# Kernel tuning notes

Hardware: AMD Instinct MI355X
Metric: run time of the kernel (lower is better)

## Reference

```python
"""Hybrid decoder layer: parallel RG-LRU and sliding-window sink attention branches with Griffin-style sigmoid-gated merge.

Inputs:
  x            (BATCH, SEQ, D_MODEL) float32 residual stream
  meta_tokens  (N_META, D_MODEL) learned Hymba-style meta tokens, prepended before layer 1
  per-layer parameters are stacked on a leading DEPTH axis.
Output:
  (BATCH, SEQ, D_MODEL): the stream after DEPTH post-norm (DeepNorm) layers, meta tokens dropped.

Per layer, on the shared stream h of length T = N_META + SEQ:
  z = h @ w_in + b_in, with its columns partitioned into
      [rnn x | rnn gate | q | k | v | attn gate | merge gates (2*D_MODEL)]
  A: causal depthwise conv (width 4) -> RG-LRU (block-diagonal gates, associative scan over positions) -> * silu(rnn gate) -> w_rnn_out
  B: rotary q/k -> sliding-window (128) GQA with per-head sinks, meta tokens always visible, banded 128-blocks -> * silu(attn gate) -> w_attn_out
  merged = sigmoid(g_A) * A + sigmoid(g_B) * B ; out = merged @ w_o + b_o
  h <- LayerNorm(alpha * h + out)
"""
import jax, jax.numpy as jnp
from jax import lax

D_MODEL = 2048
BATCH = 8
SEQ = 2048
DEPTH = 1

N_META = 16
D_RNN = D_MODEL
N_RNN_BLOCKS = 8
RNN_BLOCK = D_RNN // N_RNN_BLOCKS
CONV_WIDTH = 4
LRU_C = 8.0
LRU_MIN_RAD = 0.9
LRU_MAX_RAD = 0.999
HEAD_DIM = 64
N_Q_HEADS = D_MODEL // HEAD_DIM
N_KV_HEADS = N_Q_HEADS // 8
GROUP = N_Q_HEADS // N_KV_HEADS
D_ATTN = N_Q_HEADS * HEAD_DIM
D_KV = N_KV_HEADS * HEAD_DIM
WINDOW = 128
BLOCK = 128
ROPE_THETA = 10000.0
NEG_INF = -1e30
N_BRANCHES = 2
LN_EPS = 1e-5
DEEPNORM_ALPHA = (2.0 * DEPTH) ** 0.25
DEEPNORM_BETA = (8.0 * DEPTH) ** -0.25
OFF_GR = D_RNN
OFF_Q = 2 * D_RNN
OFF_K = OFF_Q + D_ATTN
OFF_V = OFF_K + D_KV
OFF_GA = OFF_V + D_KV
OFF_G = OFF_GA + D_ATTN
D_IN = OFF_G + N_BRANCHES * D_MODEL


def layer_norm(x, g, b):
    xf = x.astype(jnp.float32)
    mu = xf.mean(-1, keepdims=True)
    var = jnp.square(xf - mu).mean(-1, keepdims=True)
    y = (xf - mu) * lax.rsqrt(var + LN_EPS)
    return (y * g.astype(jnp.float32) + b.astype(jnp.float32)).astype(x.dtype)


def rope(x, pos):
    half = HEAD_DIM // 2
    inv = ROPE_THETA ** (-jnp.arange(half, dtype=jnp.float32) / half)
    ang = pos.astype(jnp.float32)[:, None] * inv[None, :]
    cos = jnp.cos(ang)[None, :, None, :]
    sin = jnp.sin(ang)[None, :, None, :]
    xf = x.astype(jnp.float32)
    x1, x2 = xf[..., :half], xf[..., half:]
    return jnp.concatenate([x1 * cos - x2 * sin, x2 * cos + x1 * sin], axis=-1).astype(x.dtype)


def causal_depthwise_conv(x, w, b):
    T = x.shape[1]
    xp = jnp.pad(x, ((0, 0), (CONV_WIDTH - 1, 0), (0, 0)))
    y = b
    for k in range(CONV_WIDTH):
        s = CONV_WIDTH - 1 - k
        y = y + w[k] * xp[:, s:s + T]
    return y


def rg_lru(x, w_ra, b_ra, w_ri, b_ri, lam):
    B, T, _ = x.shape
    xb = x.reshape(B, T, N_RNN_BLOCKS, RNN_BLOCK)
    gate_r = jax.nn.sigmoid((jnp.einsum('btnc,ncd->btnd', xb, w_ra).reshape(B, T, D_RNN) + b_ra).astype(jnp.float32))
    gate_i = jax.nn.sigmoid((jnp.einsum('btnc,ncd->btnd', xb, w_ri).reshape(B, T, D_RNN) + b_ri).astype(jnp.float32))
    log_a = LRU_C * gate_r * jax.nn.log_sigmoid(lam.astype(jnp.float32))
    a = jnp.exp(log_a)
    mult = jnp.sqrt(-jnp.expm1(2.0 * log_a))
    mult = jnp.where((jnp.arange(T) == 0)[None, :, None], 1.0, mult)
    u = mult * gate_i * x.astype(jnp.float32)

    def combine(left, right):
        a1, b1 = left
        a2, b2 = right
        return a1 * a2, a2 * b1 + b2

    _, h = lax.associative_scan(combine, (a, u), axis=1)
    return h.astype(x.dtype)


def sliding_window_sink_attention(q, k, v, sinks):
    B, T = q.shape[:2]
    pad = BLOCK - N_META
    Lp = T + pad
    NB = Lp // BLOCK
    padf = lambda t: jnp.pad(t, ((0, 0), (pad, 0), (0, 0), (0, 0)))
    qb = padf(q).reshape(B, NB, BLOCK, N_KV_HEADS, GROUP, HEAD_DIM)
    kb = padf(k).reshape(B, NB, BLOCK, N_KV_HEADS, HEAD_DIM)
    vb = padf(v).reshape(B, NB, BLOCK, N_KV_HEADS, HEAD_DIM)

    def banded(t):
        prev = jnp.pad(t, ((0, 0), (1, 0), (0, 0), (0, 0), (0, 0)))[:, :NB]
        meta = jnp.broadcast_to(t[:, :1, pad:], (B, NB, N_META, N_KV_HEADS, HEAD_DIM))
        return jnp.concatenate([meta, prev, t], axis=2)

    kk, vv = banded(kb), banded(vb)

    qi = jnp.arange(NB)[:, None] * BLOCK + jnp.arange(BLOCK)[None, :]
    jb = (jnp.arange(NB)[:, None] - 1) * BLOCK + jnp.arange(2 * BLOCK)[None, :]
    jm = pad + jnp.arange(N_META)
    band_ok = ((jb[:, None, :] >= BLOCK) & (jb[:, None, :] <= qi[:, :, None])
               & (qi[:, :, None] - jb[:, None, :] < WINDOW))
    meta_ok = jnp.broadcast_to(jm[None, None, :] <= qi[:, :, None], (NB, BLOCK, N_META))
    mask = jnp.concatenate([meta_ok, band_ok], axis=-1)

    s = jnp.einsum('bnqkgd,bnskd->bnkgqs', qb, kk).astype(jnp.float32) * (HEAD_DIM ** -0.5)
    s = jnp.where(mask[None, :, None, None], s, NEG_INF)
    sink = sinks.astype(jnp.float32).reshape(N_KV_HEADS, GROUP)[None, None, :, :, None, None]
    m = jnp.maximum(s.max(-1, keepdims=True), sink)
    p = jnp.exp(s - m)
    denom = p.sum(-1, keepdims=True) + jnp.exp(sink - m)
    o = jnp.einsum('bnkgqs,bnskd->bnqkgd', (p / denom).astype(v.dtype), vv)
    return o.reshape(B, Lp, D_ATTN)[:, pad:]


def hybrid_layer(h, pos, w_in, b_in, conv_w, conv_b, w_ra, b_ra, w_ri, b_ri, lam, sinks,
                 w_rnn_out, w_attn_out, w_o, b_o, ln_g, ln_b):
    B, T, _ = h.shape
    z = h @ w_in + b_in
    xr, gr, q, k, v, ga, mg = jnp.split(z, [OFF_GR, OFF_Q, OFF_K, OFF_V, OFF_GA, OFF_G], axis=-1)

    hr = rg_lru(causal_depthwise_conv(xr, conv_w, conv_b), w_ra, b_ra, w_ri, b_ri, lam)
    y_a = (hr * jax.nn.silu(gr)) @ w_rnn_out

    q = rope(q.reshape(B, T, N_Q_HEADS, HEAD_DIM), pos)
    k = rope(k.reshape(B, T, N_KV_HEADS, HEAD_DIM), pos)
    v = v.reshape(B, T, N_KV_HEADS, HEAD_DIM)
    o = sliding_window_sink_attention(q, k, v, sinks)
    y_b = (o * jax.nn.silu(ga)) @ w_attn_out

    g = jax.nn.sigmoid(mg.astype(jnp.float32)).astype(h.dtype)
    mixed = g[..., :D_MODEL] * y_a + g[..., D_MODEL:] * y_b
    out = mixed @ w_o + b_o
    return layer_norm(DEEPNORM_ALPHA * h + out, ln_g, ln_b)


def setup_inputs(seed: int = 0) -> dict:
    key = jax.random.key(seed)
    ks = jax.random.split(key, 24)
    f32 = jnp.float32
    nrm = lambda k, shape, scale: jax.random.normal(k, shape, f32) * scale
    u = jax.random.uniform(ks[12], (DEPTH, D_RNN), f32, LRU_MIN_RAD, LRU_MAX_RAD)
    s_rad = u ** (1.0 / LRU_C)
    lru_lambda = jnp.log(s_rad) - jnp.log1p(-s_rad)
    return {
        "x": jax.random.normal(ks[0], (BATCH, SEQ, D_MODEL), f32),
        "meta_tokens": nrm(ks[1], (N_META, D_MODEL), 1.0),
        "ln_emb_g": 1.0 + nrm(ks[2], (D_MODEL,), 0.01),
        "ln_emb_b": nrm(ks[3], (D_MODEL,), 0.01),
        "w_in": nrm(ks[4], (DEPTH, D_MODEL, D_IN), D_MODEL ** -0.5),
        "b_in": nrm(ks[5], (DEPTH, D_IN), 0.01),
        "conv_w": nrm(ks[6], (DEPTH, CONV_WIDTH, D_RNN), CONV_WIDTH ** -0.5),
        "conv_b": nrm(ks[7], (DEPTH, D_RNN), 0.01),
        "w_ra": nrm(ks[8], (DEPTH, N_RNN_BLOCKS, RNN_BLOCK, RNN_BLOCK), RNN_BLOCK ** -0.5),
        "b_ra": nrm(ks[9], (DEPTH, D_RNN), 0.01),
        "w_ri": nrm(ks[10], (DEPTH, N_RNN_BLOCKS, RNN_BLOCK, RNN_BLOCK), RNN_BLOCK ** -0.5),
        "b_ri": nrm(ks[11], (DEPTH, D_RNN), 0.01),
        "lru_lambda": lru_lambda,
        "sinks": nrm(ks[13], (DEPTH, N_Q_HEADS), 0.5),
        "w_rnn_out": nrm(ks[14], (DEPTH, D_RNN, D_MODEL), D_RNN ** -0.5 * DEEPNORM_BETA),
        "w_attn_out": nrm(ks[15], (DEPTH, D_ATTN, D_MODEL), D_ATTN ** -0.5 * DEEPNORM_BETA),
        "w_o": nrm(ks[16], (DEPTH, D_MODEL, D_MODEL), D_MODEL ** -0.5 * DEEPNORM_BETA),
        "b_o": nrm(ks[17], (DEPTH, D_MODEL), 0.01),
        "ln_g": 1.0 + nrm(ks[18], (DEPTH, D_MODEL), 0.01),
        "ln_b": nrm(ks[19], (DEPTH, D_MODEL), 0.01),
    }


def reference(x, meta_tokens, ln_emb_g, ln_emb_b, w_in, b_in, conv_w, conv_b, w_ra, b_ra, w_ri, b_ri,
              lru_lambda, sinks, w_rnn_out, w_attn_out, w_o, b_o, ln_g, ln_b):
    B = x.shape[0]
    meta = jnp.broadcast_to(meta_tokens.astype(x.dtype)[None], (B, N_META, D_MODEL))
    h = jnp.concatenate([meta, x], axis=1)
    h = layer_norm(h, ln_emb_g, ln_emb_b)
    pos = jnp.arange(h.shape[1])
    for l in range(DEPTH):
        h = hybrid_layer(h, pos, w_in[l], b_in[l], conv_w[l], conv_b[l], w_ra[l], b_ra[l], w_ri[l], b_ri[l],
                         lru_lambda[l], sinks[l], w_rnn_out[l], w_attn_out[l], w_o[l], b_o[l], ln_g[l], ln_b[l])
    return h[:, N_META:]
```

## Files before the change

### kernel.hip

```cpp
#include <hip/hip_runtime.h>
#include <cstdio>
#include <cstdint>

#ifndef MK_SPLIT
#define MK_SPLIT 0
#endif

namespace pg8 {
#define PG8_LAS __attribute__((address_space(3)))
typedef unsigned short bf16_t;
typedef short bf16x8 __attribute__((ext_vector_type(8)));
typedef float f32x4 __attribute__((ext_vector_type(4)));
typedef unsigned u32x4 __attribute__((ext_vector_type(4)));
constexpr int BM = 256, BK = 64, HALF = 128, HTB = HALF * BK * 2, STAGE_BYTES = 8 * HTB, NXCD = 8, WGM = 8;

__host__ __device__ __forceinline__ int lds_byte(int r, int c) { const int st = (r >> 4) * 2 + (c >> 5), rr = r & 15, cc = c & 31, ob = rr * 64 + cc * 2; return st * 1024 + (ob ^ (((ob >> 9) & 1) << 5)); }
__host__ __device__ __forceinline__ void stage_rc(int b, int& R, int& C) { const int st = b / 1024, sb = b % 1024, swz = sb ^ (((sb >> 9) & 1) << 5); R = (st >> 1) * 16 + swz / 64; C = (st & 1) * 32 + (swz % 64) / 2; }
__host__ __device__ __forceinline__ int perm32(int rho) { const int n = rho >> 4, i = rho & 15; return 8 * (i >> 2) + 4 * n + (i & 3); }

struct Unit { int pm, pn; };
struct Gemm { const bf16_t* A; const bf16_t* Bt; int M, N, K; };

struct StaticOrder {
    int nM, nN, nwg, G, c;
// ... 126 lines not shown
#undef PG8_WAIT_V
#undef PG8_WAIT_L
#undef PG8_BAR
#undef PG8_SCHED
}
}

constexpr int NWAVES = 8;
constexpr int DM = 2048, BATCH = 8, SEQ = 2048, NMETA = 16, TT = SEQ + NMETA, M = BATCH * SEQ, DIN = 12800;
constexpr int OFF_GR = 2048, OFF_Q = 4096, OFF_K = 6144, OFF_V = 6400, OFF_GA = 6656, OFF_G = 8704;
constexpr int DKV = 256, NKV = 4, GROUP = 8, HD = 64;
constexpr float LN_EPS = 1e-5f;
constexpr float DN_ALPHA = 1.189207115002721f;
constexpr float LOG2E = 1.4426950408889634f;
constexpr float QSCALE = 0.125f * LOG2E;

constexpr size_t MiB = 1u << 20;
constexpr size_t WS_CTL = 0, CTL_ZERO_BYTES = 1 * MiB;
constexpr size_t WS_STATS = 1 * MiB;
constexpr size_t WS_ROPE = 1 * MiB + 256 * 1024;
constexpr size_t WS_KVMETA = 1 * MiB + 832 * 1024;
constexpr size_t WS_LNP = 2 * MiB;
constexpr size_t WS_WG = 6 * MiB;
constexpr size_t WS_WIN = 8 * MiB;
constexpr size_t WS_WY = 58 * MiB;
constexpr size_t WS_WO = 74 * MiB;
constexpr size_t WS_XR = 82 * MiB;
constexpr size_t WS_K = 148 * MiB, WS_V = 156 * MiB;
constexpr size_t WS_AC = 164 * MiB;
constexpr size_t WS_MG = 292 * MiB;
constexpr size_t WS_MIX = 420 * MiB;
constexpr size_t WS_END = 484 * MiB;
constexpr size_t OUT_H = 0, OUT_Q = 64 * MiB;

constexpr int CW_TMO = 0, CW_CODE = 1, CW_BAR = 4096;

constexpr int RING_BYTES = 131072, LDSCTL_OFF = RING_BYTES, MISC_OFF = LDSCTL_OFF + 320, LDS_BYTES = 147456;

#define GAS __attribute__((address_space(1)))
#define LAS __attribute__((address_space(3)))
typedef unsigned short bf16;
typedef unsigned v4u __attribute__((ext_vector_type(4)));
typedef unsigned v2u __attribute__((ext_vector_type(2)));
typedef float f32x4 __attribute__((ext_vector_type(4)));
typedef float f32x2 __attribute__((ext_vector_type(2)));
typedef float f32x16 __attribute__((ext_vector_type(16)));
typedef short bf16x8 __attribute__((ext_vector_type(8)));
typedef short s16x4 __attribute__((ext_vector_type(4)));
typedef GAS unsigned gu32;
#define RLX_AGENT __ATOMIC_RELAXED, __HIP_MEMORY_SCOPE_AGENT
#define LDS_WAIT() asm volatile("s_waitcnt lgkmcnt(0)" ::: "memory")
#define VM_WAIT() asm volatile("s_waitcnt vmcnt(0)" ::: "memory")
__device__ __forceinline__ unsigned f2bf(float f) { unsigned u = __builtin_bit_cast(unsigned, f); return (u + 0x7fffu + ((u >> 16) & 1u)) >> 16; }
__device__ __forceinline__ unsigned pk2(float lo, float hi) { return f2bf(lo) | (f2bf(hi) << 16); }
__device__ __forceinline__ float bf_lo(unsigned w) { return __builtin_bit_cast(float, w << 16); }
__device__ __forceinline__ float bf_hi(unsigned w) { return __builtin_bit_cast(float, w & 0xffff0000u); }
__device__ __forceinline__ float sigmoidf_fast(float x) { return __builtin_amdgcn_rcpf(1.f + __expf(-x)); }

#define XB_TMO      128
#define XB_XCNT(j)  (256  + 64 * (j))
#define XB_XSUB(j)  (1280 + 64 * (j))
#define XB_XGEN(j)  (2304 + 64 * (j))
#define XB_TOP      3328
#define XB_TOPGEN   3392
#define XCD_BAR_WORDS 3456
#define XB_SPIN_CAP (1u << 18)
__device__ __forceinline__ unsigned xb_ld(unsigned* p)              { return __hip_atomic_load(p, __ATOMIC_RELAXED, __HIP_MEMORY_SCOPE_AGENT); }
__device__ __forceinline__ unsigned xb_add(unsigned* p, unsigned v) { return __hip_atomic_fetch_add(p, v, __ATOMIC_RELAXED, __HIP_MEMORY_SCOPE_AGENT); }
__device__ __forceinline__ unsigned xb_xcc_id() { return (unsigned)__builtin_amdgcn_s_getreg((3 << 11) | 20) & 0xFu; }
#define XB_SPIN(cond, bar) do { unsigned _sp = 0; while (cond) { __builtin_amdgcn_s_sleep(1); \
    if ((++_sp & 255u) == 0u) { if (xb_ld(&(bar)[XB_TMO])) break; if (_sp > XB_SPIN_CAP) { atomicAdd(&(bar)[XB_TMO], 1u); break; } } } } while (0)
struct XcdBarrier { unsigned* bar; unsigned x; volatile LAS unsigned* st; };
__device__ __forceinline__ XcdBarrier xcd_barrier_post(unsigned* bar, volatile LAS unsigned* st) {
    XcdBarrier b; b.bar = bar; b.x = xb_xcc_id(); b.st = st;
    if (threadIdx.x == 0) (void)xb_add(&bar[XB_XCNT(b.x)], 1u);
    return b;
}
__device__ __forceinline__ void xcd_barrier_complete(unsigned* bar, unsigned x, unsigned& nloc, unsigned& nx) {
    const unsigned G = gridDim.x * gridDim.y * gridDim.z;
    unsigned sum, cnt, mine, sp = 0u;
    for (;;) {
        sum = 0u; cnt = 0u; mine = 0u;
#pragma unroll
        for (unsigned j = 0; j < 16; ++j) { const unsigned c = xb_ld(&bar[XB_XCNT(j)]); sum += c; cnt += (c > 0u) ? 1u : 0u; mine = (j == x) ? c : mine; }
        if (sum == G) break;
        __builtin_amdgcn_s_sleep(1);
        if ((++sp & 255u) == 0u) { if (xb_ld(&bar[XB_TMO])) break; if (sp > XB_SPIN_CAP) { atomicAdd(&bar[XB_TMO], 1u); break; } }
    }
    nloc = mine > 0u ? mine : 1u; nx = cnt > 0u ? cnt : 1u;
}
__device__ __forceinline__ void xcd_barrier(const XcdBarrier& b) {
    asm volatile("s_waitcnt vmcnt(0)" ::: "memory");
    __syncthreads();
    if (threadIdx.x == 0) {
        unsigned* bar = b.bar;
        __builtin_amdgcn_s_waitcnt(0);
        unsigned nloc = b.st[0], nx = b.st[1];
        if (nloc == 0u) { xcd_barrier_complete(bar, b.x, nloc, nx); b.st[0] = nloc; b.st[1] = nx; }
        const unsigned old = xb_add(&bar[XB_XSUB(b.x)], 1u);
        const unsigned gen = old / nloc;
        if (old + 1u == (gen + 1u) * nloc) {
            __builtin_amdgcn_fence(__ATOMIC_RELEASE, "agent");
            asm volatile("s_waitcnt vmcnt(0)" ::: "memory");
            const unsigned og = xb_add(&bar[XB_TOP], 1u);
            const unsigned tg = og / nx;
            if (og + 1u == (tg + 1u) * nx) xb_add(&bar[XB_TOPGEN], 1u);
            else XB_SPIN(xb_ld(&bar[XB_TOPGEN]) == tg, bar);
// ... 136 lines not shown

struct EpiZ {
    static constexpr bool PERM = true, HAS_MID = false;
    const float* bias; const float* cosT; const float* sinT; bf16 *XR, *AC, *Q, *Kb, *Vb, *MG;
    __device__ __forceinline__ void operator()(const f32x4 (&acc)[2][2][4][2], const pg8::Unit& u, int wr, int wc, int fr, int fq) const {
        const int pn = u.pn; const int row0 = u.pm * 256 + wr * 64 + fr;
        const int lc0 = pn * 256 + wc * 64 + 8 * fq;
        f32x4 bv[2][2];
#pragma unroll
        for (int bj = 0; bj < 2; ++bj)
#pragma unroll
            for (int n = 0; n < 2; ++n) bv[bj][n] = *(const f32x4*)(bias + lc0 + 32 * bj + 4 * n);
        if (pn >= 16 && pn < 25) {
            const bool isq = pn < 24; bf16* dst = isq ? Q : Kb; const int pitch = isq ? DM : DKV; const int cb = (isq ? (pn - 16) * 256 : 0) + wc * 64 + 8 * fq; const float sc = isq ? QSCALE : 1.f;
#pragma unroll
            for (int ai = 0; ai < 2; ++ai)
#pragma unroll
                for (int m = 0; m < 4; ++m) { const int row = row0 + ai * 128 + m * 16; const int pos = NMETA + (row & (SEQ - 1));
                    const f32x4 c0 = *(const f32x4*)(cosT + pos * 32 + 8 * fq), c1 = *(const f32x4*)(cosT + pos * 32 + 8 * fq + 4), s0 = *(const f32x4*)(sinT + pos * 32 + 8 * fq), s1 = *(const f32x4*)(sinT + pos * 32 + 8 * fq + 4);
                    const f32x4 a0 = acc[ai][0][m][0] + bv[0][0], a1 = acc[ai][0][m][1] + bv[0][1], b0 = acc[ai][1][m][0] + bv[1][0], b1 = acc[ai][1][m][1] + bv[1][1];
                    const f32x4 y0 = (a0 * c0 - b0 * s0) * sc, y1 = (a1 * c1 - b1 * s1) * sc, z0 = (b0 * c0 + a0 * s0) * sc, z1 = (b1 * c1 + a1 * s1) * sc;
                    v4u w; w.x = pk2(y0[0], y0[1]); w.y = pk2(y0[2], y0[3]); w.z = pk2(y1[0], y1[1]); w.w = pk2(y1[2], y1[3]);
                    *(GAS v4u*)(dst + (size_t)row * pitch + cb) = w;
                    w.x = pk2(z0[0], z0[1]); w.y = pk2(z0[2], z0[3]); w.z = pk2(z1[0], z1[1]); w.w = pk2(z1[2], z1[3]);
                    *(GAS v4u*)(dst + (size_t)row * pitch + cb + 32) = w; }
            return;
        }
        int act, pitch, cb; bf16* dst; int rowadd = 0;
        if (pn < 8) { act = 0; dst = XR; pitch = DM; cb = lc0; rowadd = 1; }
        else if (pn < 16) { act = 1; dst = AC; pitch = 2 * DM; cb = lc0 - OFF_GR; }
        else if (pn == 25) { act = 0; dst = Vb; pitch = DKV; cb = lc0 - OFF_V; }
        else if (pn < 34) { act = 1; dst = AC; pitch = 2 * DM; cb = DM + lc0 - OFF_GA; }
        else { act = 2; dst = MG; pitch = 2 * DM; cb = lc0 - OFF_G; }
#pragma unroll
        for (int ai = 0; ai < 2; ++ai)
#pragma unroll
            for (int m = 0; m < 4; ++m) { const int row = row0 + ai * 128 + m * 16; const size_t orow = rowadd ? (size_t)(row + NMETA * ((row >> 11) + 1)) : (size_t)row;
#pragma unroll
                for (int bj = 0; bj < 2; ++bj) { f32x4 v0 = acc[ai][bj][m][0] + bv[bj][0], v1 = acc[ai][bj][m][1] + bv[bj][1];
                    if (act == 1) {
#pragma unroll
                        for (int j = 0; j < 4; ++j) { v0[j] = v0[j] * sigmoidf_fast(v0[j]); v1[j] = v1[j] * sigmoidf_fast(v1[j]); } }
                    else if (act == 2) {
#pragma unroll
                        for (int j = 0; j < 4; ++j) { v0[j] = sigmoidf_fast(v0[j]); v1[j] = sigmoidf_fast(v1[j]); } }
                    v4u w; w.x = pk2(v0[0], v0[1]); w.y = pk2(v0[2], v0[3]); w.z = pk2(v1[0], v1[1]); w.w = pk2(v1[2], v1[3]);
                    *(GAS v4u*)(dst + orow * pitch + cb + 32 * bj) = w; } }
    }
};

constexpr int XC_PITCH = 528;
template <int CTRL> __device__ __forceinline__ float dpp_f(float oldv, float src) {
    return __builtin_bit_cast(float, __builtin_amdgcn_update_dpp(__builtin_bit_cast(int, oldv), __builtin_bit_cast(int, src), CTRL, 0xF, 0xF, false)); }
#define SCAN_STEP(S_) do { const float Ap0 = dpp_f<0x110 + S_>(1.f, A0), Bp0 = dpp_f<0x110 + S_>(0.f, B0), Ap1 = dpp_f<0x110 + S_>(1.f, A1), Bp1 = dpp_f<0x110 + S_>(0.f, B1); \
    B0 = A0 * Bp0 + B0; A0 = A0 * Ap0; B1 = A1 * Bp1 + B1; A1 = A1 * Ap1; } while (0)

__device__ __forceinline__ void p2_scan_item(Frame& F, int item) {
    const int b = item >> 5, nb = (item >> 2) & 7, q = item & 3;
    const int tid = F.tid, lane = F.lane, w = F.wave, fr = lane & 15, fq = lane >> 4;
    const bf16* XR = (const bf16*)(F.ws + WS_XR) + (size_t)b * TT * DM + nb * 256;
    bf16* AC = (bf16*)(F.ws + WS_AC);
    LAS unsigned char* xcl = F.lds;
    bf16x8 wf[8];
    { const bf16* wg = (const bf16*)(F.ws + WS_WG) + ((size_t)nb * 512 + q * 128 + w * 16 + fr) * 256 + 8 * fq;
#pragma unroll
      for (int ks = 0; ks < 8; ++ks) wf[ks] = *(const GAS bf16x8*)(wg + 32 * ks); }
    const int cg = tid & 31, oct = tid >> 5;
    float cw[4][8], cbv[8];
    { const int gch = nb * 256 + 8 * cg;
#pragma unroll
      for (int k = 0; k < 4; ++k) { const f32x4 a = *(const GAS f32x4*)(F.conv_w + k * DM + gch), bq = *(const GAS f32x4*)(F.conv_w + k * DM + gch + 4);
          cw[k][0] = a.x; cw[k][1] = a.y; cw[k][2] = a.z; cw[k][3] = a.w; cw[k][4] = bq.x; cw[k][5] = bq.y; cw[k][6] = bq.z; cw[k][7] = bq.w; }
      const f32x4 a = *(const GAS f32x4*)(F.conv_b + gch), bq = *(const GAS f32x4*)(F.conv_b + gch + 4);
      cbv[0] = a.x; cbv[1] = a.y; cbv[2] = a.z; cbv[3] = a.w; cbv[4] = bq.x; cbv[5] = bq.y; cbv[6] = bq.z; cbv[7] = bq.w; }
    const int chl = 64 * q + 8 * w + 2 * fq, gch0 = nb * 256 + chl;
    const float bra0 = F.b_ra[gch0], bra1 = F.b_ra[gch0 + 1], bri0 = F.b_ri[gch0], bri1 = F.b_ri[gch0 + 1];
    const float c80 = -8.f * log1pf(expf(-F.lam[gch0])), c81 = -8.f * log1pf(expf(-F.lam[gch0 + 1]));
    float hin0 = 0.f, hin1 = 0.f;
    v4u xrow[11];
#define LOAD_ROWS(c_) do { _Pragma("unroll") for (int i = 0; i < 11; ++i) { int p = 128 * (c_) + 8 * oct - 3 + i; const bool ok = p >= 0; p = p < 0 ? 0 : (p > TT - 1 ? TT - 1 : p); \
            v4u v = *(const GAS v4u*)(XR + (size_t)p * DM + 8 * cg); if (!ok) v = (v4u){0u, 0u, 0u, 0u}; xrow[i] = v; } } while (0)
    LOAD_ROWS(0);
    constexpr int NCH = 17;
    for (int c = 0; c < NCH; ++c) {
#pragma unroll
        for (int e = 0; e < 8; ++e) {
            float y[8];
#pragma unroll
            for (int j = 0; j < 8; ++j) y[j] = cbv[j];
#pragma unroll
            for (int k = 0; k < 4; ++k) { const v4u r = xrow[e + 3 - k];
                y[0] += cw[k][0] * bf_lo(r.x); y[1] += cw[k][1] * bf_hi(r.x); y[2] += cw[k][2] * bf_lo(r.y); y[3] += cw[k][3] * bf_hi(r.y);
                y[4] += cw[k][4] * bf_lo(r.z); y[5] += cw[k][5] * bf_hi(r.z); y[6] += cw[k][6] * bf_lo(r.w); y[7] += cw[k][7] * bf_hi(r.w); }
            v4u o; o.x = pk2(y[0], y[1]); o.y = pk2(y[2], y[3]); o.z = pk2(y[4], y[5]); o.w = pk2(y[6], y[7]);
            *(LAS v4u*)(xcl + (8 * oct + e) * XC_PITCH + 16 * cg) = o;
        }
        if (c + 1 < NCH) LOAD_ROWS(c + 1);
        LDS_WAIT(); __syncthreads();
        const int nmt = (c == NCH - 1) ? 1 : 8;
        for (int mt = 0; mt < nmt; ++mt) {
            const int p = 128 * c + 16 * mt + fr;
            pg8::f32x4 acc = (pg8::f32x4){0.f, 0.f, 0.f, 0.f};
#pragma unroll
            for (int ks = 0; ks < 8; ++ks) { const bf16x8 xf = *(const LAS bf16x8*)(xcl + (16 * mt + fr) * XC_PITCH + 64 * ks + 16 * fq);
                acc = __builtin_amdgcn_mfma_f32_16x16x32_bf16(wf[ks], xf, acc, 0, 0, 0); }
            const unsigned xcw = *(const LAS unsigned*)(xcl + (16 * mt + fr) * XC_PITCH + 2 * chl);
            const float xc0 = bf_lo(xcw), xc1 = bf_hi(xcw);
            unsigned grw = 0u; const size_t orow = (size_t)(b * SEQ + p - NMETA);
            if (p >= NMETA) grw = *(const GAS unsigned*)(AC + orow * (2 * DM) + gch0);
            const float gr0 = sigmoidf_fast(acc[0] + bra0), gr1 = sigmoidf_fast(acc[1] + bra1), gi0 = sigmoidf_fast(acc[2] + bri0), gi1 = sigmoidf_fast(acc[3] + bri1);
            const float la0 = gr0 * c80, la1 = gr1 * c81;
            float A0 = __expf(la0), A1 = __expf(la1);
            const float x20 = 2.f * la0, x21 = 2.f * la1;
            const float em0 = x20 > -0.05f ? -x20 * (1.f + x20 * (0.5f + x20 * (0.16666667f + x20 * 0.041666668f))) : 1.f - __expf(x20);
            const float em1 = x21 > -0.05f ? -x21 * (1.f + x21 * (0.5f + x21 * (0.16666667f + x21 * 0.041666668f))) : 1.f - __expf(x21);
            float mu0 = sqrtf(em0), mu1 = sqrtf(em1); if (p == 0) { mu0 = 1.f; mu1 = 1.f; }
            float B0 = mu0 * gi0 * xc0, B1 = mu1 * gi1 * xc1;
            SCAN_STEP(1); SCAN_STEP(2); SCAN_STEP(4); SCAN_STEP(8);
            const float h0 = A0 * hin0 + B0, h1 = A1 * hin1 + B1;
            hin0 = __shfl(h0, (lane & 48) | 15); hin1 = __shfl(h1, (lane & 48) | 15);
            if (p >= NMETA) *(GAS unsigned*)(AC + orow * (2 * DM) + gch0) = pk2(h0 * bf_lo(grw), h1 * bf_hi(grw));
        }
        __syncthreads();
    }
}

constexpr int NKEY = 288;
constexpr int KCH = NKEY * 16 + 16;
constexpr int ATT_K = 0, ATT_V = 8 * KCH, ATT_VH = NKEY * 64, ATT_WS = ATT_V + 2 * ATT_VH, ATT_BYTES = ATT_WS + NWAVES * 256;
static_assert(ATT_BYTES <= RING_BYTES && (ATT_V % 16) == 0, "attention LDS map");
__device__ __forceinline__ int crow(int r, int hi) { return (r & 3) + 8 * (r >> 2) + 4 * hi; }
__device__ __forceinline__ s16x4 vtr(const LAS unsigned char* p) { typedef short v4i16_t __attribute__((ext_vector_type(4))); return __builtin_bit_cast(s16x4, __builtin_amdgcn_ds_read_tr16_b64_v4i16((LAS v4i16_t*)p)); }

__device__ __forceinline__ void p2_attn_item(Frame& F, int item) {
    const int b = item >> 6, kvh = (item >> 4) & 3, jb = item & 15;
    const int tid = F.tid, lane = F.lane, w = F.wave, r32 = lane & 31, hi = lane >> 5;
    const bf16* Kg = (const bf16*)(F.ws + WS_K); const bf16* Vg = (const bf16*)(F.ws + WS_V); const bf16* KVm = (const bf16*)(F.ws + WS_KVMETA);
    const bf16* Qg = (const bf16*)((unsigned char*)F.out + OUT_Q); bf16* AC = (bf16*)(F.ws + WS_AC);
    LAS unsigned char* L = F.lds;
    for (int piece = tid; piece < NKEY * 8; piece += 512) {
        const int key = piece >> 3, c = piece & 7; v4u kv = (v4u){0u, 0u, 0u, 0u}, vv = (v4u){0u, 0u, 0u, 0u};
        if (key < 16) { kv = *(const GAS v4u*)(KVm + key * DKV + kvh * 64 + 8 * c); vv = *(const GAS v4u*)(KVm + 16 * DKV + key * DKV + kvh * 64 + 8 * c); }
        else if (key >= 32) { const int t = 128 * (jb - 1) + (key - 32);
            if (t >= 0) { const size_t row = (size_t)(b * SEQ + t); kv = *(const GAS v4u*)(Kg + row * DKV + kvh * 64 + 8 * c); vv = *(const GAS v4u*)(Vg + row * DKV + kvh * 64 + 8 * c); } }
        *(LAS v4u*)(L + ATT_K + c * KCH + key * 16) = kv;
        *(LAS v4u*)(L + ATT_V + (c >> 2) * ATT_VH + (key >> 4) * 1024 + (key & 15) * 64 + (c & 3) * 16) = vv;
    }
    LDS_WAIT(); __syncthreads();
    const int hq = kvh * GROUP + w;
    const float sink2 = F.sinks[hq] * LOG2E;
    LAS float* wsf = (LAS float*)(L + ATT_WS) + w * 64;
    const LAS unsigned char* kbase = L + ATT_K + hi * KCH + r32 * 16;
    const LAS unsigned char* vbase = L + ATT_V + ((lane >> 4) & 1) * 32 + (lane & 3) * 8 + (4 * hi + ((lane & 15) >> 2)) * 64;
    for (int qs = 0; qs < 4; ++qs) {
        const int tok0 = 128 * jb + 32 * qs;
        const bf16* qp = Qg + (size_t)(b * SEQ + tok0 + r32) * DM + hq * 64 + hi * 8;
        bf16x8 qr[4];
#pragma unroll
        for (int d0 = 0; d0 < 4; ++d0) qr[d0] = *(const GAS bf16x8*)(qp + 16 * d0);
        f32x16 s[6];
#pragma unroll
        for (int ti = 0; ti < 6; ++ti) {
            const int krow = ti == 0 ? 0 : 32 + 32 * (qs + ti - 1);
            f32x16 a = (f32x16){0.f, 0.f, 0.f, 0.f, 0.f, 0.f, 0.f, 0.f, 0.f, 0.f, 0.f, 0.f, 0.f, 0.f, 0.f, 0.f};
#pragma unroll
            for (int d0 = 0; d0 < 4; ++d0) { const bf16x8 kf = *(const LAS bf16x8*)(kbase + (2 * d0) * KCH + krow * 16); a = __builtin_amdgcn_mfma_f32_32x32x16_bf16(kf, qr[d0], a, 0, 0, 0); }
            s[ti] = a;
        }
        const float NEG = -1e30f;
        const bool first = (jb == 0);
#pragma unroll
        for (int r = 0; r < 16; ++r) { const int kk = crow(r, hi);
            if (kk >= 16) s[0][r] = NEG;
            if (!(kk > r32) || first) s[1][r] = NEG;
            if (!(kk <= r32)) s[5][r] = NEG; }
        if (first) {
#pragma unroll
            for (int ti = 2; ti < 5; ++ti) if (qs + ti - 1 < 4) {
#pragma unroll
                for (int r = 0; r < 16; ++r) s[ti][r] = NEG; } }
        float mx = sink2;
#pragma unroll
        for (int ti = 0; ti < 6; ++ti)
#pragma unroll
            for (int r = 0; r < 16; ++r) mx = fmaxf(mx, s[ti][r]);
        { auto rr = __builtin_amdgcn_permlane32_swap(__float_as_uint(mx), __float_as_uint(mx), false, false); mx = fmaxf(__uint_as_float(rr[0]), __uint_as_float(rr[1])); }
        float lsum = 0.f;
#pragma unroll
        for (int ti = 0; ti < 6; ++ti)
#pragma unroll
            for (int r = 0; r < 16; ++r) { const float pv = __builtin_amdgcn_exp2f(s[ti][r] - mx); s[ti][r] = pv; lsum += pv; }
        { auto rr = __builtin_amdgcn_permlane32_swap(__float_as_uint(lsum), __float_as_uint(lsum), false, false); lsum = __uint_as_float(rr[0]) + __uint_as_float(rr[1]); }
        lsum += __builtin_amdgcn_exp2f(sink2 - mx);
        f32x16 o[2]; o[0] = (f32x16){0.f, 0.f, 0.f, 0.f, 0.f, 0.f, 0.f, 0.f, 0.f, 0.f, 0.f, 0.f, 0.f, 0.f, 0.f, 0.f}; o[1] = o[0];
#pragma unroll
        for (int ti = 0; ti < 6; ++ti) {
            const int krow = ti == 0 ? 0 : 32 + 32 * (qs + ti - 1);
            v4u pw0, pw1;
            pw0.x = pk2(s[ti][0], s[ti][1]); pw0.y = pk2(s[ti][2], s[ti][3]); pw0.z = pk2(s[ti][4], s[ti][5]); pw0.w = pk2(s[ti][6], s[ti][7]);
            pw1.x = pk2(s[ti][8], s[ti][9]); pw1.y = pk2(s[ti][10], s[ti][11]); pw1.z = pk2(s[ti][12], s[ti][13]); pw1.w = pk2(s[ti][14], s[ti][15]);
#pragma unroll
            for (int d0 = 0; d0 < 2; ++d0)
#pragma unroll
                for (int ks = 0; ks < 2; ++ks) { const LAS unsigned char* vp = vbase + d0 * ATT_VH + ((krow >> 4) + ks) * 1024;
                    const s16x4 lo = vtr(vp), hh = vtr(vp + 512);
                    const bf16x8 vf = (bf16x8){lo[0], lo[1], lo[2], lo[3], hh[0], hh[1], hh[2], hh[3]};
                    o[d0] = __builtin_amdgcn_mfma_f32_32x32x16_bf16(__builtin_bit_cast(bf16x8, ks ? pw1 : pw0), vf, o[d0], 0, 0, 0); }
        }
        if (hi == 0) wsf[r32] = lsum;
        LDS_WAIT();
#pragma unroll
        for (int r = 0; r < 16; ++r) { const int qi = crow(r, hi); const float rl = __builtin_amdgcn_rcpf(wsf[qi]);
            bf16* dst = AC + (size_t)(b * SEQ + tok0 + qi) * (2 * DM) + DM + hq * 64 + r32;
#pragma unroll
            for (int d0 = 0; d0 < 2; ++d0) { const float ga = bf_lo((unsigned)dst[32 * d0]); dst[32 * d0] = (unsigned short)f2bf(o[d0][r] * rl * ga); } }
        LDS_WAIT();
    }
    __syncthreads();
}

struct EpiMix {
    static constexpr bool PERM = true, HAS_MID = true;
    const bf16* MG; bf16* MIX;
    __device__ __forceinline__ void mid(pg8::f32x4 (&acc)[2][2][4][2], const pg8::Unit& u, int wr, int wc, int fr, int fq) const {
        int row0 = u.pm * 256 + wr * 64 + fr, col0 = u.pn * 256 + wc * 32 + 8 * fq;
        asm volatile("" : "+v"(row0), "+v"(col0));
#pragma unroll
        for (int ai = 0; ai < 2; ++ai)
#pragma unroll
            for (int m = 0; m < 4; ++m) { const bf16* gp = MG + (size_t)(row0 + ai * 128 + m * 16) * (2 * DM) + col0;
#pragma unroll
                for (int bj = 0; bj < 2; ++bj) { const v4u ga = *(const GAS v4u*)(gp + 128 * bj), gb = *(const GAS v4u*)(gp + DM + 128 * bj);
                    pg8::f32x4 r0, r1;
                    r0[0] = bf_lo(ga.x) * __builtin_amdgcn_rcpf(bf_lo(gb.x)); r0[1] = bf_hi(ga.x) * __builtin_amdgcn_rcpf(bf_hi(gb.x)); r0[2] = bf_lo(ga.y) * __builtin_amdgcn_rcpf(bf_lo(gb.y)); r0[3] = bf_hi(ga.y) * __builtin_amdgcn_rcpf(bf_hi(gb.y));
                    r1[0] = bf_lo(ga.z) * __builtin_amdgcn_rcpf(bf_lo(gb.z)); r1[1] = bf_hi(ga.z) * __builtin_amdgcn_rcpf(bf_hi(gb.z)); r1[2] = bf_lo(ga.w) * __builtin_amdgcn_rcpf(bf_lo(gb.w)); r1[3] = bf_hi(ga.w) * __builtin_amdgcn_rcpf(bf_hi(gb.w));
                    acc[ai][bj][m][0] *= r0; acc[ai][bj][m][1] *= r1; }
                asm volatile("" : "+v"(acc[ai][0][m][0]), "+v"(acc[ai][0][m][1]), "+v"(acc[ai][1][m][0]), "+v"(acc[ai][1][m][1]));
                asm volatile("" ::: "memory"); }
    }
    __device__ __forceinline__ void operator()(const pg8::f32x4 (&acc)[2][2][4][2], const pg8::Unit& u, int wr, int wc, int fr, int fq) const {
        const int row0 = u.pm * 256 + wr * 64 + fr, col0 = u.pn * 256 + wc * 32 + 8 * fq;
#pragma unroll
        for (int ai = 0; ai < 2; ++ai)
#pragma unroll
            for (int m = 0; m < 4; ++m) { const size_t row = (size_t)(row0 + ai * 128 + m * 16); const bf16* gp = MG + row * (2 * DM) + DM + col0;
#pragma unroll
                for (int bj = 0; bj < 2; ++bj) { const v4u gb = *(const GAS v4u*)(gp + 128 * bj); const pg8::f32x4 v0 = acc[ai][bj][m][0], v1 = acc[ai][bj][m][1];
                    v4u wv; wv.x = pk2(v0[0] * bf_lo(gb.x), v0[1] * bf_hi(gb.x)); wv.y = pk2(v0[2] * bf_lo(gb.y), v0[3] * bf_hi(gb.y)); wv.z = pk2(v1[0] * bf_lo(gb.z), v1[1] * bf_hi(gb.z)); wv.w = pk2(v1[2] * bf_lo(gb.w), v1[3] * bf_hi(gb.w));
                    *(GAS v4u*)(MIX + row * DM + col0 + 128 * bj) = wv; } }
    }
};
struct EpiOut {
    static constexpr bool PERM = false, HAS_MID = false;
    const float *x, *stats, *lne_g, *lne_b, *b_o; float* out; float* lnp;
    __device__ __forceinline__ void operator()(const pg8::f32x4 (&acc)[2][2][4][2], const pg8::Unit& u, int wr, int wc, int fr, int fq) const {
        const int row0 = u.pm * 256 + wr * 64 + fr;
        float ps[2][4], pq[2][4]; f32x2 st[2][4];
#pragma unroll
        for (int ai = 0; ai < 2; ++ai)
#pragma unroll
            for (int m = 0; m < 4; ++m) { ps[ai][m] = 0.f; pq[ai][m] = 0.f; st[ai][m] = *(const GAS f32x2*)(stats + 2 * (row0 + ai * 128 + m * 16)); }
#pragma unroll
        for (int bj = 0; bj < 2; ++bj)
#pragma unroll
            for (int n = 0; n < 2; ++n) { const int col = u.pn * 256 + bj * 128 + wc * 32 + n * 16 + 4 * fq;
                const f32x4 bo = *(const GAS f32x4*)(b_o + col), gg = *(const GAS f32x4*)(lne_g + col), be = *(const GAS f32x4*)(lne_b + col);
#pragma unroll
                for (int ai = 0; ai < 2; ++ai)
// ... 41 lines not shown
    SEAM(1);
    if (IN(2)) {
        p2_scan_item(F, F.vcu);
        p2_attn_item(F, 2 * F.vcu); p2_attn_item(F, 2 * F.vcu + 1);
    }
    SEAM(2);
    if (IN(3)) {
        pg8::Gemm g{(const bf16*)(F.ws + WS_AC), (const bf16*)(F.ws + WS_WY), M, DM, 2 * DM}; pg8::StaticOrder S; S.init(M, DM, F.G, (int)blockIdx.x);
        EpiMix E{(const bf16*)(F.ws + WS_MG), (bf16*)(F.ws + WS_MIX)};
        pg8::gemm_phase<EpiMix, pg8::StaticOrder, true, true>(F.lds, g, S, E);
    }
    SEAM(3);
    if (IN(4)) {
        pg8::Gemm g{(const bf16*)(F.ws + WS_MIX), (const bf16*)(F.ws + WS_WO), M, DM, DM}; pg8::StaticOrder S; S.init(M, DM, F.G, (int)blockIdx.x);
        EpiOut E{F.x, (const float*)(F.ws + WS_STATS), F.lne_g, F.lne_b, F.b_o, F.out, (float*)(F.ws + WS_LNP)};
        pg8::gemm_phase<EpiOut, pg8::StaticOrder, true, true>(F.lds, g, S, E);
    }
    SEAM(4);
    if (IN(5)) {
        const float* lnp = (const float*)(F.ws + WS_LNP);
        const int gw = F.vcu * NWAVES + F.wave, NGW = F.G * NWAVES;
        for (int m = gw; m < M; m += NGW) {
            float s = 0.f, q2 = 0.f; if (F.lane < 32) { const f32x2 p = *(const GAS f32x2*)(lnp + ((size_t)m * 32 + F.lane) * 2); s = p.x; q2 = p.y; }
            s = wave_sum(s); q2 = wave_sum(q2);
            const float mean = s * (1.f / DM), var = fmaxf(q2 * (1.f / DM) - mean * mean, 0.f), rstd = 1.f / sqrtf(var + LN_EPS);
            GAS f32x4* o = (GAS f32x4*)(F.out + (size_t)m * DM) + F.lane;
#pragma unroll
            for (int j = 0; j < 8; ++j) { const f32x4 v = o[64 * j], gg = *((const GAS f32x4*)F.ln_g + F.lane + 64 * j), bb = *((const GAS f32x4*)F.ln_b + F.lane + 64 * j);
                o[64 * j] = (v - mean) * rstd * gg + bb; }
        }
    }
#undef IN
#undef SEAM
}

extern "C" void kernel_launch(void* const* d_in, const int* in_sizes, int n_in, void* d_out, int out_size, void* d_ws, size_t ws_size, hipStream_t stream) {
    static int grid = 0;
    if (grid == 0) {
        if (n_in != 20 || in_sizes[0] != M * DM || out_size != M * DM || ws_size < WS_END) {
            fprintf(stderr, "kernel_launch: unexpected shapes: n_in %d in0 %d out %d ws %zu (need >= %zu)\n", n_in, n_in > 0 ? in_sizes[0] : -1, out_size, ws_size, (size_t)WS_END); grid = -1; return; }
        int dev = 0, cus = 0;
        if (hipGetDevice(&dev) != hipSuccess || hipDeviceGetAttribute(&cus, hipDeviceAttributeMultiprocessorCount, dev) != hipSuccess) { grid = -1; return; }
        if (hipFuncSetAttribute((const void*)hyb_fwd, hipFuncAttributeMaxDynamicSharedMemorySize, LDS_BYTES) != hipSuccess) { fprintf(stderr, "kernel_launch: hipFuncSetAttribute failed\n"); grid = -1; return; }
        (void)hipGetLastError();
        grid = cus;
        if (grid != 256) fprintf(stderr, "kernel_launch: %d CUs; this kernel is laid out for 256\n", grid);
    }
    if (grid < 0) return;
    if (hipMemsetAsync((char*)d_ws + WS_CTL, 0, CTL_ZERO_BYTES, stream) != hipSuccess) return;
    Args a{};
    for (int i = 0; i < 20; ++i) a.in[i] = (const float*)d_in[i];
    a.out = (float*)d_out; a.ws = (unsigned char*)d_ws;
#if MK_SPLIT
    for (int ph = 0; ph < 6; ++ph) { a.ph_lo = ph; a.ph_hi = ph + 1; hipLaunchKernelGGL(hyb_fwd, dim3(grid), dim3(NWAVES * 64), LDS_BYTES, stream, a); }
#else
    a.ph_lo = 0; a.ph_hi = 6; hipLaunchKernelGGL(hyb_fwd, dim3(grid), dim3(NWAVES * 64), LDS_BYTES, stream, a);
#endif
}
```

Measured before the change: 1.672 ms.

## Prefetch gates and Q, stage attention output in LDS, use hardware bf16 conversion

The RG-LRU scan phase now prefetches the rnn gate values for all 8 row tiles before the conv step. It unpacks input rows to float once, replaces the shuffle-based carry broadcast with a DPP broadcast of the scan totals, and reuses exp(la) to compute 1-exp(2la). The attention phase loads K/V pieces into registers before the LDS stores and double-buffers Q loads across query sub-blocks. It also writes gated output through a per-wave LDS staging area with coalesced 16-byte global loads and stores, where before it did scalar 2-byte read-modify-writes. pk2 now uses the compiler's native bf16 conversion, and a probe macro controls the phase order in split mode; the trade-off is extra registers and LDS.

Result: faster. 1.552 ms (-7.2%).

```diff
diff --git a/kernel.hip b/kernel.hip
--- a/kernel.hip
+++ b/kernel.hip
@@ -202,7 +202,8 @@
 #define LDS_WAIT() asm volatile("s_waitcnt lgkmcnt(0)" ::: "memory")
 #define VM_WAIT() asm volatile("s_waitcnt vmcnt(0)" ::: "memory")
 __device__ __forceinline__ unsigned f2bf(float f) { unsigned u = __builtin_bit_cast(unsigned, f); return (u + 0x7fffu + ((u >> 16) & 1u)) >> 16; }
-__device__ __forceinline__ unsigned pk2(float lo, float hi) { return f2bf(lo) | (f2bf(hi) << 16); }
+typedef __bf16 bf16x2_t __attribute__((ext_vector_type(2)));
+__device__ __forceinline__ unsigned pk2(float lo, float hi) { const float __attribute__((ext_vector_type(2))) v = {lo, hi}; return __builtin_bit_cast(unsigned, __builtin_convertvector(v, bf16x2_t)); }
 __device__ __forceinline__ float bf_lo(unsigned w) { return __builtin_bit_cast(float, w << 16); }
 __device__ __forceinline__ float bf_hi(unsigned w) { return __builtin_bit_cast(float, w & 0xffff0000u); }
 __device__ __forceinline__ float sigmoidf_fast(float x) { return __builtin_amdgcn_rcpf(1.f + __expf(-x)); }
@@ -445,6 +446,7 @@
 constexpr int XC_PITCH = 528;
 template <int CTRL> __device__ __forceinline__ float dpp_f(float oldv, float src) {
     return __builtin_bit_cast(float, __builtin_amdgcn_update_dpp(__builtin_bit_cast(int, oldv), __builtin_bit_cast(int, src), CTRL, 0xF, 0xF, false)); }
+__device__ __forceinline__ float bcast15(float v) { const float a = dpp_f<0xFF>(v, v); const float b = dpp_f<0x104>(a, a); return dpp_f<0x108>(b, b); }
 #define SCAN_STEP(S_) do { const float Ap0 = dpp_f<0x110 + S_>(1.f, A0), Bp0 = dpp_f<0x110 + S_>(0.f, B0), Ap1 = dpp_f<0x110 + S_>(1.f, A1), Bp1 = dpp_f<0x110 + S_>(0.f, B1); \
     B0 = A0 * Bp0 + B0; A0 = A0 * Ap0; B1 = A1 * Bp1 + B1; A1 = A1 * Ap1; } while (0)
 
@@ -470,58 +472,63 @@
     const float bra0 = F.b_ra[gch0], bra1 = F.b_ra[gch0 + 1], bri0 = F.b_ri[gch0], bri1 = F.b_ri[gch0 + 1];
     const float c80 = -8.f * log1pf(expf(-F.lam[gch0])), c81 = -8.f * log1pf(expf(-F.lam[gch0 + 1]));
     float hin0 = 0.f, hin1 = 0.f;
+    bf16* acp = AC + (size_t)(b * SEQ + fr - NMETA) * (2 * DM) + gch0;
     v4u xrow[11];
 #define LOAD_ROWS(c_) do { _Pragma("unroll") for (int i = 0; i < 11; ++i) { int p = 128 * (c_) + 8 * oct - 3 + i; const bool ok = p >= 0; p = p < 0 ? 0 : (p > TT - 1 ? TT - 1 : p); \
             v4u v = *(const GAS v4u*)(XR + (size_t)p * DM + 8 * cg); if (!ok) v = (v4u){0u, 0u, 0u, 0u}; xrow[i] = v; } } while (0)
     LOAD_ROWS(0);
     constexpr int NCH = 17;
     for (int c = 0; c < NCH; ++c) {
-#pragma unroll
-        for (int e = 0; e < 8; ++e) {
+        unsigned grw[8];
+#pragma unroll
+        for (int mt = 0; mt < 8; ++mt) { const int p0 = 128 * c + 16 * mt; grw[mt] = 0u;
+            if (p0 >= NMETA && p0 < TT) grw[mt] = *(const GAS unsigned*)(acp + (size_t)p0 * (2 * DM)); }
+        { float xf[11][8];
+#pragma unroll
+          for (int i = 0; i < 11; ++i) { const v4u r = xrow[i]; xf[i][0] = bf_lo(r.x); xf[i][1] = bf_hi(r.x); xf[i][2] = bf_lo(r.y); xf[i][3] = bf_hi(r.y); xf[i][4] = bf_lo(r.z); xf[i][5] = bf_hi(r.z); xf[i][6] = bf_lo(r.w); xf[i][7] = bf_hi(r.w); }
+#pragma unroll
+          for (int e = 0; e < 8; ++e) {
             float y[8];
 #pragma unroll
-            for (int j = 0; j < 8; ++j) y[j] = cbv[j];
-#pragma unroll
-            for (int k = 0; k < 4; ++k) { const v4u r = xrow[e + 3 - k];
-                y[0] += cw[k][0] * bf_lo(r.x); y[1] += cw[k][1] * bf_hi(r.x); y[2] += cw[k][2] * bf_lo(r.y); y[3] += cw[k][3] * bf_hi(r.y);
-                y[4] += cw[k][4] * bf_lo(r.z); y[5] += cw[k][5] * bf_hi(r.z); y[6] += cw[k][6] * bf_lo(r.w); y[7] += cw[k][7] * bf_hi(r.w); }
+            for (int j = 0; j < 8; ++j) y[j] = cbv[j] + cw[0][j] * xf[e + 3][j] + cw[1][j] * xf[e + 2][j] + cw[2][j] * xf[e + 1][j] + cw[3][j] * xf[e][j];
             v4u o; o.x = pk2(y[0], y[1]); o.y = pk2(y[2], y[3]); o.z = pk2(y[4], y[5]); o.w = pk2(y[6], y[7]);
             *(LAS v4u*)(xcl + (8 * oct + e) * XC_PITCH + 16 * cg) = o;
-        }
+          } }
         if (c + 1 < NCH) LOAD_ROWS(c + 1);
         LDS_WAIT(); __syncthreads();
         const int nmt = (c == NCH - 1) ? 1 : 8;
-        for (int mt = 0; mt < nmt; ++mt) {
-            const int p = 128 * c + 16 * mt + fr;
+#pragma unroll
+        for (int mt = 0; mt < 8; ++mt) { if (mt < nmt) {
+            const int p0 = 128 * c + 16 * mt;
             pg8::f32x4 acc = (pg8::f32x4){0.f, 0.f, 0.f, 0.f};
 #pragma unroll
             for (int ks = 0; ks < 8; ++ks) { const bf16x8 xf = *(const LAS bf16x8*)(xcl + (16 * mt + fr) * XC_PITCH + 64 * ks + 16 * fq);
                 acc = __builtin_amdgcn_mfma_f32_16x16x32_bf16(wf[ks], xf, acc, 0, 0, 0); }
             const unsigned xcw = *(const LAS unsigned*)(xcl + (16 * mt + fr) * XC_PITCH + 2 * chl);
             const float xc0 = bf_lo(xcw), xc1 = bf_hi(xcw);
-            unsigned grw = 0u; const size_t orow = (size_t)(b * SEQ + p - NMETA);
-            if (p >= NMETA) grw = *(const GAS unsigned*)(AC + orow * (2 * DM) + gch0);
             const float gr0 = sigmoidf_fast(acc[0] + bra0), gr1 = sigmoidf_fast(acc[1] + bra1), gi0 = sigmoidf_fast(acc[2] + bri0), gi1 = sigmoidf_fast(acc[3] + bri1);
             const float la0 = gr0 * c80, la1 = gr1 * c81;
             float A0 = __expf(la0), A1 = __expf(la1);
             const float x20 = 2.f * la0, x21 = 2.f * la1;
-            const float em0 = x20 > -0.05f ? -x20 * (1.f + x20 * (0.5f + x20 * (0.16666667f + x20 * 0.041666668f))) : 1.f - __expf(x20);
-            const float em1 = x21 > -0.05f ? -x21 * (1.f + x21 * (0.5f + x21 * (0.16666667f + x21 * 0.041666668f))) : 1.f - __expf(x21);
-            float mu0 = sqrtf(em0), mu1 = sqrtf(em1); if (p == 0) { mu0 = 1.f; mu1 = 1.f; }
+            const float sr0 = -x20 * (1.f + x20 * (0.5f + x20 * (0.16666667f + x20 * 0.041666668f))), sr1 = -x21 * (1.f + x21 * (0.5f + x21 * (0.16666667f + x21 * 0.041666668f)));
+            const float em0 = x20 > -0.05f ? sr0 : 1.f - A0 * A0, em1 = x21 > -0.05f ? sr1 : 1.f - A1 * A1;
+            float mu0 = __builtin_amdgcn_sqrtf(em0), mu1 = __builtin_amdgcn_sqrtf(em1); if (p0 + fr == 0) { mu0 = 1.f; mu1 = 1.f; }
             float B0 = mu0 * gi0 * xc0, B1 = mu1 * gi1 * xc1;
             SCAN_STEP(1); SCAN_STEP(2); SCAN_STEP(4); SCAN_STEP(8);
             const float h0 = A0 * hin0 + B0, h1 = A1 * hin1 + B1;
-            hin0 = __shfl(h0, (lane & 48) | 15); hin1 = __shfl(h1, (lane & 48) | 15);
-            if (p >= NMETA) *(GAS unsigned*)(AC + orow * (2 * DM) + gch0) = pk2(h0 * bf_lo(grw), h1 * bf_hi(grw));
-        }
+            const float At0 = bcast15(A0), Bt0 = bcast15(B0), At1 = bcast15(A1), Bt1 = bcast15(B1);
+            hin0 = At0 * hin0 + Bt0; hin1 = At1 * hin1 + Bt1;
+            if (p0 >= NMETA) *(GAS unsigned*)(acp + (size_t)p0 * (2 * DM)) = pk2(h0 * bf_lo(grw[mt]), h1 * bf_hi(grw[mt]));
+        } }
         __syncthreads();
     }
+#undef LOAD_ROWS
 }
 
 constexpr int NKEY = 288;
 constexpr int KCH = NKEY * 16 + 16;
-constexpr int ATT_K = 0, ATT_V = 8 * KCH, ATT_VH = NKEY * 64, ATT_WS = ATT_V + 2 * ATT_VH, ATT_BYTES = ATT_WS + NWAVES * 256;
-static_assert(ATT_BYTES <= RING_BYTES && (ATT_V % 16) == 0, "attention LDS map");
+constexpr int ATT_K = 0, ATT_V = 8 * KCH, ATT_VH = NKEY * 64, ATT_WS = ATT_V + 2 * ATT_VH, ATT_OST = ATT_WS + NWAVES * 256, ATT_BYTES = ATT_OST + NWAVES * 4096;
+static_assert(ATT_BYTES <= RING_BYTES && (ATT_V % 16) == 0 && (ATT_OST % 16) == 0, "attention LDS map");
 __device__ __forceinline__ int crow(int r, int hi) { return (r & 3) + 8 * (r >> 2) + 4 * hi; }
 __device__ __forceinline__ s16x4 vtr(const LAS unsigned char* p) { typedef short v4i16_t __attribute__((ext_vector_type(4))); return __builtin_bit_cast(s16x4, __builtin_amdgcn_ds_read_tr16_b64_v4i16((LAS v4i16_t*)p)); }
 
@@ -531,26 +538,42 @@
     const bf16* Kg = (const bf16*)(F.ws + WS_K); const bf16* Vg = (const bf16*)(F.ws + WS_V); const bf16* KVm = (const bf16*)(F.ws + WS_KVMETA);
     const bf16* Qg = (const bf16*)((unsigned char*)F.out + OUT_Q); bf16* AC = (bf16*)(F.ws + WS_AC);
     LAS unsigned char* L = F.lds;
-    for (int piece = tid; piece < NKEY * 8; piece += 512) {
-        const int key = piece >> 3, c = piece & 7; v4u kv = (v4u){0u, 0u, 0u, 0u}, vv = (v4u){0u, 0u, 0u, 0u};
-        if (key < 16) { kv = *(const GAS v4u*)(KVm + key * DKV + kvh * 64 + 8 * c); vv = *(const GAS v4u*)(KVm + 16 * DKV + key * DKV + kvh * 64 + 8 * c); }
-        else if (key >= 32) { const int t = 128 * (jb - 1) + (key - 32);
-            if (t >= 0) { const size_t row = (size_t)(b * SEQ + t); kv = *(const GAS v4u*)(Kg + row * DKV + kvh * 64 + 8 * c); vv = *(const GAS v4u*)(Vg + row * DKV + kvh * 64 + 8 * c); } }
-        *(LAS v4u*)(L + ATT_K + c * KCH + key * 16) = kv;
-        *(LAS v4u*)(L + ATT_V + (c >> 2) * ATT_VH + (key >> 4) * 1024 + (key & 15) * 64 + (c & 3) * 16) = vv;
-    }
+    const int hq = kvh * GROUP + w;
+    const bf16* qp0 = Qg + (size_t)(b * SEQ + 128 * jb + r32) * DM + hq * 64 + hi * 8;
+    bf16x8 qn[4];
+#pragma unroll
+    for (int d0 = 0; d0 < 4; ++d0) qn[d0] = *(const GAS bf16x8*)(qp0 + 16 * d0);
+    { v4u kreg[5], vreg[5];
+#pragma unroll
+      for (int i = 0; i < 5; ++i) { const int piece = tid + 512 * i, key = piece >> 3, c = piece & 7; kreg[i] = (v4u){0u, 0u, 0u, 0u}; vreg[i] = (v4u){0u, 0u, 0u, 0u};
+          if (piece < NKEY * 8) {
+              if (key < 16) { kreg[i] = *(const GAS v4u*)(KVm + key * DKV + kvh * 64 + 8 * c); vreg[i] = *(const GAS v4u*)(KVm + 16 * DKV + key * DKV + kvh * 64 + 8 * c); }
+              else if (key >= 32) { const int t = 128 * (jb - 1) + (key - 32);
+                  if (t >= 0) { const size_t row = (size_t)(b * SEQ + t); kreg[i] = *(const GAS v4u*)(Kg + row * DKV + kvh * 64 + 8 * c); vreg[i] = *(const GAS v4u*)(Vg + row * DKV + kvh * 64 + 8 * c); } } } }
+#pragma unroll
+      for (int i = 0; i < 5; ++i) { const int piece = tid + 512 * i, key = piece >> 3, c = piece & 7;
+          if (piece < NKEY * 8) { *(LAS v4u*)(L + ATT_K + c * KCH + key * 16) = kreg[i];
+              *(LAS v4u*)(L + ATT_V + (c >> 2) * ATT_VH + (key >> 4) * 1024 + (key & 15) * 64 + (c & 3) * 16) = vreg[i]; } } }
     LDS_WAIT(); __syncthreads();
-    const int hq = kvh * GROUP + w;
     const float sink2 = F.sinks[hq] * LOG2E;
     LAS float* wsf = (LAS float*)(L + ATT_WS) + w * 64;
+    LAS bf16* stg = (LAS bf16*)(L + ATT_OST) + w * 2048;
     const LAS unsigned char* kbase = L + ATT_K + hi * KCH + r32 * 16;
     const LAS unsigned char* vbase = L + ATT_V + ((lane >> 4) & 1) * 32 + (lane & 3) * 8 + (4 * hi + ((lane & 15) >> 2)) * 64;
+    const bool first = (jb == 0);
+#pragma unroll 1
     for (int qs = 0; qs < 4; ++qs) {
         const int tok0 = 128 * jb + 32 * qs;
-        const bf16* qp = Qg + (size_t)(b * SEQ + tok0 + r32) * DM + hq * 64 + hi * 8;
         bf16x8 qr[4];
 #pragma unroll
-        for (int d0 = 0; d0 < 4; ++d0) qr[d0] = *(const GAS bf16x8*)(qp + 16 * d0);
+        for (int d0 = 0; d0 < 4; ++d0) qr[d0] = qn[d0];
+        if (qs < 3) {
+#pragma unroll
+            for (int d0 = 0; d0 < 4; ++d0) qn[d0] = *(const GAS bf16x8*)(qp0 + (size_t)(32 * (qs + 1)) * DM + 16 * d0); }
+        bf16* gap = AC + (size_t)(b * SEQ + tok0 + (lane >> 3)) * (2 * DM) + DM + hq * 64 + (lane & 7) * 8;
+        v4u gav[4];
+#pragma unroll
+        for (int i = 0; i < 4; ++i) gav[i] = *(const GAS v4u*)(gap + (size_t)(8 * i) * (2 * DM));
         f32x16 s[6];
 #pragma unroll
         for (int ti = 0; ti < 6; ++ti) {
@@ -561,7 +584,6 @@
             s[ti] = a;
         }
         const float NEG = -1e30f;
-        const bool first = (jb == 0);
 #pragma unroll
         for (int r = 0; r < 16; ++r) { const int kk = crow(r, hi);
             if (kk >= 16) s[0][r] = NEG;
@@ -604,9 +626,13 @@
         LDS_WAIT();
 #pragma unroll
         for (int r = 0; r < 16; ++r) { const int qi = crow(r, hi); const float rl = __builtin_amdgcn_rcpf(wsf[qi]);
-            bf16* dst = AC + (size_t)(b * SEQ + tok0 + qi) * (2 * DM) + DM + hq * 64 + r32;
-#pragma unroll
-            for (int d0 = 0; d0 < 2; ++d0) { const float ga = bf_lo((unsigned)dst[32 * d0]); dst[32 * d0] = (unsigned short)f2bf(o[d0][r] * rl * ga); } }
+            stg[qi * 64 + r32] = (unsigned short)f2bf(o[0][r] * rl); stg[qi * 64 + 32 + r32] = (unsigned short)f2bf(o[1][r] * rl); }
+        LDS_WAIT();
+#pragma unroll
+        for (int i = 0; i < 4; ++i) { const int row = 8 * i + (lane >> 3), ch = lane & 7; const v4u ov = *(const LAS v4u*)(stg + row * 64 + ch * 8); const v4u g = gav[i];
+            v4u res; res.x = pk2(bf_lo(ov.x) * bf_lo(g.x), bf_hi(ov.x) * bf_hi(g.x)); res.y = pk2(bf_lo(ov.y) * bf_lo(g.y), bf_hi(ov.y) * bf_hi(g.y));
+            res.z = pk2(bf_lo(ov.z) * bf_lo(g.z), bf_hi(ov.z) * bf_hi(g.z)); res.w = pk2(bf_lo(ov.w) * bf_lo(g.w), bf_hi(ov.w) * bf_hi(g.w));
+            *(GAS v4u*)(gap + (size_t)(8 * i) * (2 * DM)) = res; }
         LDS_WAIT();
     }
     __syncthreads();
@@ -754,7 +780,11 @@
     for (int i = 0; i < 20; ++i) a.in[i] = (const float*)d_in[i];
     a.out = (float*)d_out; a.ws = (unsigned char*)d_ws;
 #if MK_SPLIT
-    for (int ph = 0; ph < 6; ++ph) { a.ph_lo = ph; a.ph_hi = ph + 1; hipLaunchKernelGGL(hyb_fwd, dim3(grid), dim3(NWAVES * 64), LDS_BYTES, stream, a); }
+#ifndef PROBE_SEQ
+#define PROBE_SEQ {0, 1, 2, 3, 4, 5}
+#endif
+    { const int seq[] = PROBE_SEQ;
+      for (int i = 0; i < (int)(sizeof(seq) / sizeof(seq[0])); ++i) { a.ph_lo = seq[i]; a.ph_hi = seq[i] + 1; hipLaunchKernelGGL(hyb_fwd, dim3(grid), dim3(NWAVES * 64), LDS_BYTES, stream, a); } }
 #else
     a.ph_lo = 0; a.ph_hi = 6; hipLaunchKernelGGL(hyb_fwd, dim3(grid), dim3(NWAVES * 64), LDS_BYTES, stream, a);
 #endif
```
